# Optimization experiments

Measured on AMD Instinct MI355X. Metric: run time of the kernel, lower is better.

The kernel has to match this reference:

```python
import math
import jax, jax.numpy as jnp
from jax import lax
import numpy as np

D_MODEL = 1024
BATCH = 8
SEQ = 8192
DEPTH = 4
DEC_BATCH = 4
DEC_SEQ = 4096

D_GROUP = 512
N_MIXERS = 3
D_MIX = N_MIXERS * D_GROUP
D_FF = 2816
EPS = 1e-6
CONV_W = 4
CONV_LEFT = CONV_W // 2
CONV_RIGHT = CONV_W - 1 - CONV_LEFT
LRU_BLOCKS = 8
LRU_BLOCK = D_GROUP // LRU_BLOCKS
LRU_C = 8.0
SSD_HEADS = 8
SSD_HEAD_DIM = D_GROUP // SSD_HEADS
SSD_STATE = 64
SSD_GROUPS = 2
SSD_HPG = SSD_HEADS // SSD_GROUPS
SSD_CHUNK = 128
SSD_XBC = D_GROUP + 2 * SSD_GROUPS * SSD_STATE
RET_HEADS = 4
RET_HEAD_DIM = D_GROUP // RET_HEADS
RET_CHUNK = 128
ROPE_BASE = 10000.0
PROJ_SIZES = (D_GROUP, D_GROUP, D_GROUP, SSD_XBC, 2 * SSD_HEADS, D_GROUP, D_GROUP, D_GROUP, D_GROUP)
D_PROJ = 7 * D_GROUP + SSD_XBC + 2 * SSD_HEADS


def _rmsnorm(x, w):
    xf = x.astype(jnp.float32)
    xf = xf * lax.rsqrt(jnp.mean(xf * xf, axis=-1, keepdims=True) + EPS)
    return (xf * w.astype(jnp.float32)).astype(x.dtype)


def _swiglu(x, w_gu, w_down):
    g, u = jnp.split(x @ w_gu, 2, axis=-1)
    return (jax.nn.silu(g) * u) @ w_down


def _centred_dwconv(x, w, b):
    s = x.shape[1]
    xp = jnp.pad(x, ((0, 0), (CONV_LEFT, CONV_RIGHT), (0, 0)))
    out = b
    for tap in range(CONV_W):
        out = out + xp[:, tap:tap + s] * w[tap]
    return out


def _linear_scan(a, b, reverse):
    def combine(e1, e2):
        a1, b1 = e1
        a2, b2 = e2
        return a1 * a2, a2 * b1 + b2
    return lax.associative_scan(combine, (a, b), reverse=reverse, axis=1)[1]


def _rglru_group(xb, gate, conv_w, conv_b, w_a, b_a, w_i, b_i, lam):
    f32 = jnp.float32
    bsz, s, _ = xb.shape
    xc = _centred_dwconv(xb, conv_w, conv_b).astype(f32)
    xblk = xc.reshape(bsz, s, LRU_BLOCKS, LRU_BLOCK)
    h_sum = jnp.zeros_like(xc)
    for d, rev in ((0, False), (1, True)):
        r = jax.nn.sigmoid(jnp.einsum('bsni,nij->bsnj', xblk, w_a[d].astype(f32)).reshape(bsz, s, D_GROUP) + b_a[d].astype(f32))
        i = jax.nn.sigmoid(jnp.einsum('bsni,nij->bsnj', xblk, w_i[d].astype(f32)).reshape(bsz, s, D_GROUP) + b_i[d].astype(f32))
        log_a = -LRU_C * r * jax.nn.softplus(-lam[d].astype(f32))
        u = jnp.sqrt(-jnp.expm1(2.0 * log_a)) * (i * xc)
        h_sum = h_sum + _linear_scan(jnp.exp(log_a), u, rev)
    return h_sum * jax.nn.gelu(gate.astype(f32))


def _ssd_chunked(x, dt, a, bm, cm):
    bsz, s, h, p = x.shape
    L = SSD_CHUNK
    nc = s // L
    x = x.reshape(bsz, nc, L, SSD_GROUPS, SSD_HPG, p)
    dt = dt.reshape(bsz, nc, L, SSD_GROUPS, SSD_HPG)
    bm = bm.reshape(bsz, nc, L, SSD_GROUPS, SSD_STATE)
    cm = cm.reshape(bsz, nc, L, SSD_GROUPS, SSD_STATE)
    acum = jnp.cumsum(dt * a.reshape(SSD_GROUPS, SSD_HPG), axis=2)
    acum_t = jnp.moveaxis(acum, 2, -1)
    dt_t = jnp.moveaxis(dt, 2, -1)
    tril = jnp.tril(jnp.ones((L, L), dtype=bool))
    seg = acum_t[..., :, None] - acum_t[..., None, :]
    decay = jnp.exp(jnp.where(tril, seg, -jnp.inf))
    cb = jnp.einsum('bcign,bcjgn->bcgij', cm, bm)
    w = cb[:, :, :, None] * decay * dt_t[..., None, :]
    y_diag = jnp.einsum('bcgkij,bcjgkp->bcigkp', w, x)
    decay_states = jnp.exp(acum_t[..., -1:] - acum_t) * dt_t
    states = jnp.einsum('bcgkl,bclgn,bclgkp->bcgkpn', decay_states, bm, x)
    chunk_decay = jnp.exp(acum_t[..., -1])

    def step(carry, inp):
        st, ad = inp
        return carry * ad[..., None, None] + st, carry

    init = jnp.zeros((bsz, SSD_GROUPS, SSD_HPG, p, SSD_STATE), x.dtype)
    _, prev = lax.scan(step, init, (jnp.moveaxis(states, 1, 0), jnp.moveaxis(chunk_decay, 1, 0)))
    prev = jnp.moveaxis(prev, 0, 1)
    y_off = jnp.einsum('bclgn,bcgkpn,bcgkl->bclgkp', cm, prev, jnp.exp(acum_t))
    return (y_diag + y_off).reshape(bsz, s, h, p)


def _ssd_group(z, xbc, dt_raw, conv_w, conv_b, dt_bias, a_log, d_skip, norm_w):
    f32 = jnp.float32
    bsz, s, _ = xbc.shape
    nbc = SSD_GROUPS * SSD_STATE
    xbc = jax.nn.silu(_centred_dwconv(xbc, conv_w, conv_b).astype(f32))
    xs = xbc[..., :D_GROUP].reshape(bsz, s, SSD_HEADS, SSD_HEAD_DIM)
    bm = xbc[..., D_GROUP:D_GROUP + nbc].reshape(bsz, s, SSD_GROUPS, SSD_STATE)
    cm = xbc[..., D_GROUP + nbc:].reshape(bsz, s, SSD_GROUPS, SSD_STATE)
    dt = jax.nn.softplus(dt_raw.astype(f32).reshape(bsz, s, 2, SSD_HEADS) + dt_bias.astype(f32))
    a = -jnp.exp(a_log.astype(f32))
    flip = lambda t: jnp.flip(t, axis=1)
    y_f = _ssd_chunked(xs, dt[:, :, 0], a[0], bm, cm)
    y_b = flip(_ssd_chunked(flip(xs), flip(dt[:, :, 1]), a[1], flip(bm), flip(cm)))
    y = (y_f + y_b + d_skip.astype(f32)[:, None] * xs).reshape(bsz, s, D_GROUP)
    y = y * jax.nn.silu(z.astype(f32))
    y = y * lax.rsqrt(jnp.mean(y * y, axis=-1, keepdims=True) + EPS)
    return y * norm_w.astype(f32)


def _rope(t):
    s, d = t.shape[1], t.shape[-1]
    inv_freq = 1.0 / (ROPE_BASE ** (jnp.arange(0, d, 2, dtype=jnp.float32) / d))
    ang = jnp.arange(s, dtype=jnp.float32)[:, None] * inv_freq[None, :]
    cos = jnp.cos(ang)[None, :, None, :]
    sin = jnp.sin(ang)[None, :, None, :]
    t1, t2 = jnp.split(t, 2, axis=-1)
    return jnp.concatenate([t1 * cos - t2 * sin, t1 * sin + t2 * cos], axis=-1)


def _retention_group(q, k, v, g, norm_w):
    f32 = jnp.float32
    bsz, s, _ = q.shape
    L = RET_CHUNK
    nc = s // L
    shp = (bsz, s, RET_HEADS, RET_HEAD_DIM)
    cshp = (bsz, nc, L, RET_HEADS, RET_HEAD_DIM)
    q = _rope(q.astype(f32).reshape(shp)).reshape(cshp)
    k = (_rope(k.astype(f32).reshape(shp)) * RET_HEAD_DIM ** -0.5).reshape(cshp)
    v = v.astype(f32).reshape(cshp)
    log_gamma = jnp.log1p(-jnp.exp2(-5.0 - jnp.arange(RET_HEADS, dtype=f32)))
    pos = jnp.arange(L, dtype=f32)
    d_intra = jnp.exp(log_gamma[:, None, None] * jnp.abs(pos[:, None] - pos[None, :]))
    scores = jnp.einsum('bcihd,bcjhd->bchij', q, k) * d_intra
    y = jnp.einsum('bchij,bcjhe->bcihe', scores, v)
    kv_f = jnp.einsum('bclhd,bclhe,hl->bchde', k, v, jnp.exp(log_gamma[:, None] * (L - 1.0 - pos)[None]))
    kv_b = jnp.einsum('bclhd,bclhe,hl->bchde', k, v, jnp.exp(log_gamma[:, None] * pos[None]))
    cdec = jnp.exp(log_gamma * L)[:, None, None]

    def step(carry, kv):
        return carry * cdec + kv, carry

    init = jnp.zeros((bsz, RET_HEADS, RET_HEAD_DIM, RET_HEAD_DIM), f32)
    _, r_f = lax.scan(step, init, jnp.moveaxis(kv_f, 1, 0))
    _, r_b = lax.scan(step, init, jnp.moveaxis(kv_b, 1, 0), reverse=True)
    r_f = jnp.moveaxis(r_f, 0, 1)
    r_b = jnp.moveaxis(r_b, 0, 1)
    y = y + jnp.einsum('bclhd,bchde,hl->bclhe', q, r_f, jnp.exp(log_gamma[:, None] * (pos + 1.0)[None]))
    y = y + jnp.einsum('bclhd,bchde,hl->bclhe', q, r_b, jnp.exp(log_gamma[:, None] * (L - pos)[None]))
    y = y.reshape(shp)
    mu = jnp.mean(y, axis=-1, keepdims=True)
    var = jnp.mean(jnp.square(y - mu), axis=-1, keepdims=True)
    y = ((y - mu) * lax.rsqrt(var + EPS)).reshape(bsz, s, D_GROUP) * norm_w.astype(f32)
    return y * jax.nn.silu(g.astype(f32))


def _mixer(xn, l, p):
    offsets = [int(o) for o in np.cumsum(PROJ_SIZES)[:-1]]
    (lru_x, lru_gate, ssd_z, ssd_xbc, ssd_dt, ret_q, ret_k, ret_v, ret_g) = jnp.split(xn @ p['w_in'][l], offsets, axis=-1)
    y_lru = _rglru_group(lru_x, lru_gate, p['lru_conv_w'][l], p['lru_conv_b'][l], p['lru_w_a'][l], p['lru_b_a'][l], p['lru_w_i'][l], p['lru_b_i'][l], p['lru_lam'][l])
    y_ssd = _ssd_group(ssd_z, ssd_xbc, ssd_dt, p['ssd_conv_w'][l], p['ssd_conv_b'][l], p['ssd_dt_bias'][l], p['ssd_a_log'][l], p['ssd_d'][l], p['ssd_norm'][l])
    y_ret = _retention_group(ret_q, ret_k, ret_v, ret_g, p['ret_norm'][l])
    y = jnp.concatenate([y_lru, y_ssd, y_ret], axis=-1).astype(xn.dtype)
    return y @ p['w_out'][l]


def _trunk(x, p):
    for l in range(DEPTH):
        x = x + 0.5 * _swiglu(_rmsnorm(x, p['ffn1_norm'][l]), p['ffn1_w_gu'][l], p['ffn1_w_down'][l])
        x = x + _mixer(_rmsnorm(x, p['mix_norm'][l]), l, p)
        x = x + 0.5 * _swiglu(_rmsnorm(x, p['ffn2_norm'][l]), p['ffn2_w_gu'][l], p['ffn2_w_down'][l])
    return _rmsnorm(x, p['final_norm'])


def setup_inputs(seed: int = 0) -> dict:
    key = jax.random.key(seed)
    ks = jax.random.split(key, 26)
    f32 = jnp.float32

    def nrm(k, shape, scale):
        return jax.random.normal(k, shape, f32) * scale

    def gain(k, shape):
        return 1.0 + 0.02 * jax.random.normal(k, shape, f32)

    u = jax.random.uniform(ks[13], (DEPTH, 2, D_GROUP), f32, 0.9, 0.999)
    a0 = u ** (1.0 / LRU_C)
    dt0 = jnp.exp(jax.random.uniform(ks[16], (DEPTH, 2, SSD_HEADS), f32, math.log(1e-3), math.log(1e-1)))
    return {
        'x_prompt': jax.random.normal(ks[0], (BATCH, SEQ, D_MODEL), f32),
        'x_sample': jax.random.normal(ks[1], (DEC_BATCH, DEC_SEQ, D_MODEL), f32),
        'ffn1_norm': gain(ks[2], (DEPTH, D_MODEL)),
        'ffn1_w_gu': nrm(ks[3], (DEPTH, D_MODEL, 2 * D_FF), D_MODEL ** -0.5),
        'ffn1_w_down': nrm(ks[4], (DEPTH, D_FF, D_MODEL), D_FF ** -0.5),
        'mix_norm': gain(ks[5], (DEPTH, D_MODEL)),
        'w_in': nrm(ks[6], (DEPTH, D_MODEL, D_PROJ), D_MODEL ** -0.5),
        'lru_conv_w': nrm(ks[7], (DEPTH, CONV_W, D_GROUP), CONV_W ** -0.5),
        'lru_conv_b': nrm(ks[8], (DEPTH, D_GROUP), 0.02),
        'lru_w_a': nrm(ks[9], (DEPTH, 2, LRU_BLOCKS, LRU_BLOCK, LRU_BLOCK), LRU_BLOCK ** -0.5),
        'lru_b_a': nrm(ks[10], (DEPTH, 2, D_GROUP), 0.02),
        'lru_w_i': nrm(ks[11], (DEPTH, 2, LRU_BLOCKS, LRU_BLOCK, LRU_BLOCK), LRU_BLOCK ** -0.5),
        'lru_b_i': nrm(ks[12], (DEPTH, 2, D_GROUP), 0.02),
        'lru_lam': jnp.log(a0) - jnp.log1p(-a0),
        'ssd_conv_w': nrm(ks[14], (DEPTH, CONV_W, SSD_XBC), CONV_W ** -0.5),
        'ssd_conv_b': nrm(ks[15], (DEPTH, SSD_XBC), 0.02),
        'ssd_dt_bias': dt0 + jnp.log(-jnp.expm1(-dt0)),
        'ssd_a_log': jnp.log(jax.random.uniform(ks[17], (DEPTH, 2, SSD_HEADS), f32, 1.0, 16.0)),
        'ssd_d': gain(ks[18], (DEPTH, SSD_HEADS)),
# ... rest of the reference not shown
```

## Files before the change

kernel.hip:

```cpp
#include <hip/hip_runtime.h>
#include <hip/hip_cooperative_groups.h>
#include <cstdio>
#include <cstdint>
namespace cg = cooperative_groups;
namespace pg8 {
#define PG8_LAS __attribute__((address_space(3)))
typedef unsigned short bf16_t;
typedef short bf16x8 __attribute__((ext_vector_type(8)));
typedef float f32x4 __attribute__((ext_vector_type(4)));
typedef unsigned u32x4 __attribute__((ext_vector_type(4)));
constexpr int BM = 256, BK = 64, HALF = 128, HTB = HALF * BK * 2  , STAGE_BYTES = 8 * HTB, NXCD = 8, WGM = 8;

__host__ __device__ __forceinline__ int lds_byte(int r, int c) { const int st = (r >> 4) * 2 + (c >> 5), rr = r & 15, cc = c & 31, ob = rr * 64 + cc * 2; return st * 1024 + (ob ^ (((ob >> 9) & 1) << 5)); }
__host__ __device__ __forceinline__ void stage_rc(int b, int& R, int& C) { const int st = b / 1024, sb = b % 1024, swz = sb ^ (((sb >> 9) & 1) << 5); R = (st >> 1) * 16 + swz / 64; C = (st & 1) * 32 + (swz % 64) / 2; }
__host__ __device__ __forceinline__ int perm32(int rho) { const int n = rho >> 4, i = rho & 15; return 8 * (i >> 2) + 4 * n + (i & 3); }

struct Unit { int pm, pn; };
struct Gemm { const bf16_t* A; const bf16_t* Bt; int M, N, K; };

struct StaticOrder {
    int nM, nN, nwg, G, c;
    __host__ __device__ void init(int M, int N, int G_, int c_) { nM = M / BM; nN = N / BM; nwg = nM * nN; G = G_; c = c_; }
    __host__ __device__ bool next(int i, Unit& u) const {
        const long L = (long)i * G + c; if (L >= nwg) return false;
// ... 84 lines not shown
            PG8_LDB(B1, 0, 1); PG8_STAGE(PG8_SB(0, 0), b2, voffB);
            PG8_BAR; PG8_WAIT_L(0); PG8_MMA(0, 1, At, B1); PG8_BAR;
            PG8_LDA(At, 0, 1); PG8_STAGE(PG8_SA(0, 0), a2, voffA);
            PG8_BAR; PG8_WAIT_L(0); PG8_MMA(1, 0, At, B0); PG8_BAR; PG8_SCHED;
            PG8_STAGE(PG8_SB(0, 1), b2 + hstep, voffB);
            PG8_WAIT_V(6); PG8_BAR; PG8_MMA(1, 1, At, B1); PG8_BAR;
            PG8_LDB(B0, 1, 0); PG8_SCHED; PG8_LDA(At, 1, 0); PG8_STAGE(PG8_SA(0, 1), a2 + hstep, voffA);
            PG8_WAIT_L(8); PG8_BAR; PG8_WAIT_L(0); PG8_MMA(0, 0, At, B0); PG8_BAR; PG8_SCHED;
            PG8_LDB(B1, 1, 1); PG8_STAGE(PG8_SB(1, 0), b3, voffB);
            PG8_BAR; PG8_WAIT_L(0); PG8_MMA(0, 1, At, B1); PG8_BAR;
            PG8_LDA(At, 1, 1); PG8_STAGE(PG8_SA(1, 0), a3, voffA);
            PG8_BAR; PG8_WAIT_L(0); PG8_MMA(1, 0, At, B0); PG8_BAR; PG8_SCHED;
            PG8_STAGE(PG8_SB(1, 1), b3 + hstep, voffB);
            PG8_WAIT_V(6); PG8_BAR; PG8_MMA(1, 1, At, B1); PG8_BAR;
            }
        }
        if constexpr (ALIGN_EPI) { if (wr == 0) PG8_BAR; }
        if constexpr (!Epi::AFTER_DRAIN) { E(acc, cur, wr, wc, fr, fq); S.done(cur); }
        if (!has_next) break;
#pragma unroll
        for (int a = 0; a < 2; ++a)
#pragma unroll
            for (int b = 0; b < 2; ++b)
#pragma unroll
                for (int m = 0; m < 4; ++m)
#pragma unroll
                    for (int n = 0; n < 2; ++n) acc[a][b][m][n] = (f32x4){0.f, 0.f, 0.f, 0.f};
        cur = nxt; cA = nA; cB = nB; ++ui;
        if constexpr (ALIGN_EPI) { if (wr == 1) PG8_BAR; }
    }
    PG8_WAIT_V(0);
    if constexpr (!ALIGN_EPI) { if (wr == 0) PG8_BAR; }
    PG8_BAR;
    if constexpr (Epi::AFTER_DRAIN) { E.fused(acc, cur, wr, wc, fr, fq, lds, wid, lane); S.done(cur); }
#undef PG8_SA
#undef PG8_SB
#undef PG8_STAGE
#undef PG8_LDA
#undef PG8_LDB
#undef PG8_MMA
#undef PG8_WAIT_V
#undef PG8_WAIT_L
#undef PG8_BAR
#undef PG8_SCHED
}
}
#ifndef PG8_SP2
#define PG8_SP2 true
#endif
#ifndef PG8_ALIGN
#define PG8_ALIGN true
#endif

#define LAS __attribute__((address_space(3)))
typedef unsigned short bf16;
typedef float f32x4 __attribute__((ext_vector_type(4)));
typedef float f32x8 __attribute__((ext_vector_type(8)));
typedef short bf16x8 __attribute__((ext_vector_type(8)));
typedef unsigned u32x4 __attribute__((ext_vector_type(4)));
typedef unsigned u32x2 __attribute__((ext_vector_type(2)));

constexpr int DM = 1024, DFF = 2816, NGU = 5632, NIN = 4608, NMIX = 1536, NLAYER = 4;
constexpr int TT = 81920, THALF = 40960, PLD = NIN  , YLD = NMIX;
constexpr int W_IN_SRC = 4368;
constexpr float EPSN = 1e-6f;
constexpr int PC_LRUX = 0, PC_GATE = 512, PC_Z = 1024, PC_XBC = 1536, PC_Q = 2304, PC_K = 2816, PC_V = 3328, PC_G = 3840, PC_DT = 4352;

constexpr size_t al256(size_t x) { return (x + 255) & ~(size_t)255; }
constexpr size_t SZ_WGU = (size_t)NGU * DM * 2, SZ_WD = (size_t)DM * DFF * 2, SZ_WIN = (size_t)NIN * DM * 2, SZ_WOUT = (size_t)DM * NMIX * 2;
constexpr size_t WS_WGU1 = 0;
constexpr size_t WS_WD1 = WS_WGU1 + NLAYER * SZ_WGU;
constexpr size_t WS_WIN = WS_WD1 + NLAYER * SZ_WD;
constexpr size_t WS_WOUT = WS_WIN + NLAYER * SZ_WIN;
constexpr size_t WS_WGU2 = WS_WOUT + NLAYER * SZ_WOUT;
constexpr size_t WS_WD2 = WS_WGU2 + NLAYER * SZ_WGU;
constexpr size_t WS_XB = al256(WS_WD2 + NLAYER * SZ_WD);
constexpr size_t WS_SSQ = al256(WS_XB + (size_t)TT * DM * 2);
constexpr size_t WS_ROPE = al256(WS_SSQ + (size_t)TT * 16 * 4);
constexpr size_t WS_BIG = al256(WS_ROPE + (size_t)8192 * 64 * 4 * 2);
constexpr size_t WS_PROJ = WS_BIG;
constexpr size_t WS_Y = al256(WS_PROJ + (size_t)THALF * PLD * 2);
constexpr size_t WS_YB = al256(WS_Y + (size_t)THALF * YLD * 2);
constexpr size_t WS_CXB = al256(WS_YB + (size_t)THALF * YLD * 2);
constexpr size_t WS_END1 = al256(WS_CXB + (size_t)THALF * 768 * 2);
constexpr size_t WS_H = WS_BIG;
constexpr size_t WS_END2 = al256(WS_H + (size_t)TT * DFF * 2);
constexpr size_t WS_NEED = WS_END1 > WS_END2 ? WS_END1 : WS_END2;

constexpr int LDS_BYTES = 147456;

__device__ __forceinline__ float bflo(unsigned w) { return __builtin_bit_cast(float, w << 16); }
__device__ __forceinline__ float bfhi(unsigned w) { return __builtin_bit_cast(float, w & 0xffff0000u); }
__device__ __forceinline__ float bf2f(bf16 b) { return __builtin_bit_cast(float, (unsigned)b << 16); }
__device__ __forceinline__ bf16 f2bf(float f) { unsigned u = __builtin_bit_cast(unsigned, f); return (bf16)((u + 0x7fffu + ((u >> 16) & 1u)) >> 16); }
__device__ __forceinline__ unsigned pk2(float lo, float hi) { return pg8::cvt_pk_bf16(lo, hi); }
__device__ __forceinline__ f32x8 unpack8(u32x4 w) { f32x8 o; o[0] = bflo(w.x); o[1] = bfhi(w.x); o[2] = bflo(w.y); o[3] = bfhi(w.y); o[4] = bflo(w.z); o[5] = bfhi(w.z); o[6] = bflo(w.w); o[7] = bfhi(w.w); return o; }
__device__ __forceinline__ u32x4 pack8(f32x8 v) { u32x4 w; w.x = pk2(v[0], v[1]); w.y = pk2(v[2], v[3]); w.z = pk2(v[4], v[5]); w.w = pk2(v[6], v[7]); return w; }
__device__ __forceinline__ f32x8 ld8f(const float* p) { const f32x4 a = *(const f32x4*)p, b = *(const f32x4*)(p + 4); f32x8 o; o[0] = a[0]; o[1] = a[1]; o[2] = a[2]; o[3] = a[3]; o[4] = b[0]; o[5] = b[1]; o[6] = b[2]; o[7] = b[3]; return o; }
__device__ __forceinline__ float sigm(float x) { return __builtin_amdgcn_rcpf(1.0f + __expf(-x)); }
__device__ __forceinline__ float siluf(float x) { return x * sigm(x); }
__device__ __forceinline__ float softplusf(float x) { return fmaxf(x, 0.f) + log1pf(__expf(-fabsf(x))); }
__device__ __forceinline__ float gelu_tanh(float x) { const float y = 0.7978845608028654f * (x + 0.044715f * x * x * x); const float t = 1.0f - 2.0f * __builtin_amdgcn_rcpf(1.0f + __expf(2.0f * y)); return 0.5f * x * (1.0f + t); }
__device__ __forceinline__ float wave_sum(float v) {
#pragma unroll
    for (int o = 1; o < 64; o <<= 1) v += __shfl_xor(v, o);
    return v;
}
__device__ __forceinline__ float row_rs(const float* ssq, size_t row) {
    const f32x4 a = *(const f32x4*)(ssq + row * 16), b = *(const f32x4*)(ssq + row * 16 + 4), c = *(const f32x4*)(ssq + row * 16 + 8), d = *(const f32x4*)(ssq + row * 16 + 12);
    const float s = ((a[0] + a[1]) + (a[2] + a[3])) + ((b[0] + b[1]) + (b[2] + b[3])) + ((c[0] + c[1]) + (c[2] + c[3])) + ((d[0] + d[1]) + (d[2] + d[3]));
    return rsqrtf(s * (1.0f / DM) + EPSN);
}
__device__ __forceinline__ int launder_tid() { int t = threadIdx.x; asm volatile("" : "+v"(t)); return t; }
#define MFMA16(a, b, c) __builtin_amdgcn_mfma_f32_16x16x32_bf16((a), (b), (c), 0, 0, 0)
__device__ __forceinline__ bf16x8 ldfrag(const LAS bf16* p) { return *(const LAS bf16x8*)p; }

struct EpiGU {
    static constexpr bool PERM = true, AFTER_DRAIN = false;
    bf16* H; const float* ssq;
    __device__ __forceinline__ void operator()(const pg8::f32x4 (&acc)[2][2][4][2], const pg8::Unit& u, int wr, int wc, int fr, int fq) const {
        const int row0 = u.pm * 256 + wr * 64 + fr, col0 = u.pn * 128 + wc * 32 + 8 * fq;
#pragma unroll
        for (int ai = 0; ai < 2; ++ai)
#pragma unroll
            for (int m = 0; m < 4; ++m) {
                const size_t row = (size_t)(row0 + ai * 128 + m * 16);
                const float rs = row_rs(ssq, row);
                const pg8::f32x4 g0 = acc[ai][0][m][0] * rs, g1 = acc[ai][0][m][1] * rs, u0 = acc[ai][1][m][0] * rs, u1 = acc[ai][1][m][1] * rs;
                u32x4 w;
                w.x = pk2(siluf(g0[0]) * u0[0], siluf(g0[1]) * u0[1]); w.y = pk2(siluf(g0[2]) * u0[2], siluf(g0[3]) * u0[3]);
                w.z = pk2(siluf(g1[0]) * u1[0], siluf(g1[1]) * u1[1]); w.w = pk2(siluf(g1[2]) * u1[2], siluf(g1[3]) * u1[3]);
                *(u32x4*)(H + row * DFF + col0) = w;
                asm volatile("" ::: "memory");
            }
    }
};
struct EpiProj {
    static constexpr bool PERM = true, AFTER_DRAIN = false;
    bf16* P; const float* ssq; int row_off; const float* rcos; const float* rsin;
    __device__ __forceinline__ void operator()(const pg8::f32x4 (&acc)[2][2][4][2], const pg8::Unit& u, int wr, int wc, int fr, int fq) const {
        const int row0 = u.pm * 256 + wr * 64 + fr, col0 = u.pn * 256 + wc * 32 + 8 * fq;
        if (u.pn >= 9 && u.pn <= 12) {
            const float ksc = u.pn >= 11 ? 0.08838834764831845f : 1.0f;
            const int d0 = 32 * (wc & 1) + 8 * fq, colr = u.pn * 256 + 128 * (wc >> 1) + d0;
#pragma unroll
            for (int ai = 0; ai < 2; ++ai)
#pragma unroll
                for (int m = 0; m < 4; ++m) {
                    const size_t row = (size_t)(row0 + ai * 128 + m * 16);
                    const int gr = (int)row + row_off, pos = gr < 65536 ? (gr & 8191) : (gr & 4095);
                    const float rs = row_rs(ssq, (size_t)gr) * ksc;
                    u32x4 w1, w2;
#pragma unroll
                    for (int n = 0; n < 2; ++n) {
                        const pg8::f32x4 cs = *(const pg8::f32x4*)(rcos + (size_t)pos * 64 + d0 + 4 * n), sn = *(const pg8::f32x4*)(rsin + (size_t)pos * 64 + d0 + 4 * n);
                        const pg8::f32x4 t1 = acc[ai][0][m][n] * rs, t2 = acc[ai][1][m][n] * rs;
                        const pg8::f32x4 o1 = t1 * cs - t2 * sn, o2 = t1 * sn + t2 * cs;
                        if (n == 0) { w1.x = pk2(o1[0], o1[1]); w1.y = pk2(o1[2], o1[3]); w2.x = pk2(o2[0], o2[1]); w2.y = pk2(o2[2], o2[3]); }
                        else { w1.z = pk2(o1[0], o1[1]); w1.w = pk2(o1[2], o1[3]); w2.z = pk2(o2[0], o2[1]); w2.w = pk2(o2[2], o2[3]); }
                    }
                    *(u32x4*)(P + row * PLD + colr) = w1; *(u32x4*)(P + row * PLD + colr + 64) = w2;
                    asm volatile("" ::: "memory");
                }
            return;
        }
#pragma unroll
        for (int ai = 0; ai < 2; ++ai)
// ... 369 lines not shown
            for (int ct = 0; ct < 8; ++ct) {
                f32x4 a = (f32x4){0.f, 0.f, 0.f, 0.f};
#pragma unroll
                for (int ks = 0; ks < 2; ++ks) a = MFMA16(ldfrag(WT + (16 * ct + fr) * LDX + 32 * ks + 8 * fq), xf[ks], a);
                Gt[ct] = a;
            }
#pragma unroll
            for (int ct = 0; ct < 4; ++ct) {
                const int c0 = 16 * ct + 4 * fq;
                const f32x4 ba = *(const LAS f32x4*)(BA + c0), bi = *(const LAS f32x4*)(BI + c0), sp = *(const LAS f32x4*)(SP + c0);
                const u32x2 xw = *(const LAS u32x2*)(XCB + t * LDX + c0);
                const float xv[4] = {bflo(xw.x), bfhi(xw.x), bflo(xw.y), bfhi(xw.y)};
                f32x4 av, uv;
#pragma unroll
                for (int e = 0; e < 4; ++e) {
                    const float r = sigm(Gt[ct][e] + ba[e]), ig = sigm(Gt[ct + 4][e] + bi[e]);
                    const float la = -r * sp[e];
                    const float a = __expf(la);
                    av[e] = a;
                    uv[e] = sqrtf(fmaxf((1.0f - a) * (1.0f + a), 0.f)) * ig * xv[e];
                }
                *(LAS f32x4*)(AA + t * 64 + c0) = av; *(LAS f32x4*)(UU + t * 64 + c0) = uv;
            }
        }
        __syncthreads();
        {
            const int ch = tid & 63, seg = tid >> 6;
            float Pp = 1.f, h = 0.f;
#pragma unroll
            for (int k = 0; k < 16; ++k) { const int o = seg * 16 + k, tt = dir ? 127 - o : o; const float a = AA[tt * 64 + ch], u = UU[tt * 64 + ch]; h = a * h + u; Pp *= a; }
            AGG[(seg * 64 + ch) * 2] = Pp; AGG[(seg * 64 + ch) * 2 + 1] = h;
            __syncthreads();
            float cin = CARRY[(c & 1) * 64 + ch];
            for (int s = 0; s < seg; ++s) cin = AGG[(s * 64 + ch) * 2] * cin + AGG[(s * 64 + ch) * 2 + 1];
            h = cin;
            bf16* yo = yout + (size_t)lrow0 * YLD + 64 * nb + ch;
#pragma unroll
            for (int k = 0; k < 16; ++k) { const int o = seg * 16 + k, tt = dir ? 127 - o : o; const float a = AA[tt * 64 + ch], u = UU[tt * 64 + ch]; h = a * h + u; yo[(size_t)tt * YLD] = f2bf(h); }
            if (seg == 7) CARRY[((c + 1) & 1) * 64 + ch] = next_reset ? 0.f : h;
        }
    }
#undef LRU_LOAD
    __syncthreads();
}

__device__ __forceinline__ void conv_prepass(const bf16* proj, bf16* cxb, const float* cw, const float* cb, int sub, int bx, int G) {
    const int tid = launder_tid();
    for (int id = bx * 512 + tid; id < 96 * (THALF / 32); id += G * 512) {
        const int cgp = id % 96, seg = id / 96, xc = 8 * cgp;
        const int row0 = seg * 32, gv = sub * 5 + (row0 >> 13), seqlen = gv < 8 ? 8192 : 4096, posb = row0 % seqlen;
#pragma unroll 1
        for (int blk = 0; blk < 4; ++blk) {
            const int r0 = row0 + 8 * blk, p0 = posb + 8 * blk;
            u32x4 raw[11];
#pragma unroll
            for (int r = 0; r < 11; ++r) { const int s_ = p0 - 2 + r; raw[r] = (u32x4){0u, 0u, 0u, 0u}; if (s_ >= 0 && s_ < seqlen) raw[r] = *(const u32x4*)(proj + (size_t)(r0 - 2 + r) * PLD + PC_XBC + xc); }
#pragma unroll
            for (int hc = 0; hc < 2; ++hc) {
                const int cl = xc + 4 * hc;
                const f32x4 w0 = *(const f32x4*)(cw + 0 * 768 + cl), w1 = *(const f32x4*)(cw + 1 * 768 + cl), w2 = *(const f32x4*)(cw + 2 * 768 + cl), w3 = *(const f32x4*)(cw + 3 * 768 + cl), bb = *(const f32x4*)(cb + cl);
                f32x4 ring[4] = {bb, bb, bb, bb};
#pragma unroll
                for (int r = 0; r < 11; ++r) {
                    const unsigned xa = raw[r][2 * hc], xb = raw[r][2 * hc + 1];
                    const f32x4 x = (f32x4){bflo(xa), bfhi(xa), bflo(xb), bfhi(xb)};
                    if (r <= 7) ring[r & 3] += w0 * x;
                    if (r >= 1 && r <= 8) ring[(r - 1) & 3] += w1 * x;
                    if (r >= 2 && r <= 9) ring[(r - 2) & 3] += w2 * x;
                    if (r >= 3) {
                        const int od = r - 3;
                        f32x4 t = ring[od & 3] + w3 * x;
                        ring[od & 3] = bb;
#pragma unroll
                        for (int e = 0; e < 4; ++e) t[e] = siluf(t[e]);
                        u32x2 pk; pk.x = pk2(t[0], t[1]); pk.y = pk2(t[2], t[3]);
                        *(u32x2*)(cxb + (size_t)(r0 + od) * 768 + cl) = pk;
                    }
                }
            }
        }
    }
}

__global__ void __launch_bounds__(512, 2) mega_fwd(Args args) {
    extern __shared__ __attribute__((aligned(16))) unsigned char lds_raw[];
    LAS unsigned char* lds = (LAS unsigned char*)lds_raw;
    cg::grid_group grid = cg::this_grid();
#define GRID_SYNC() do { asm volatile("s_waitcnt vmcnt(0) lgkmcnt(0)" ::: "memory"); __syncthreads(); grid.sync(); } while (0)
    const int wid = __builtin_amdgcn_readfirstlane(launder_tid() >> 6), G = gridDim.x, bx = blockIdx.x;
    unsigned char* ws; float* X;
    { KArgsPtr KA0 = kargs(); ws = KA0->ws; X = KA0->out; }
    bf16* XB = (bf16*)(ws + WS_XB); float* SSQ = (float*)(ws + WS_SSQ);
    float* RCOS = (float*)(ws + WS_ROPE); float* RSIN = RCOS + 8192 * 64;
    bf16* PROJ = (bf16*)(ws + WS_PROJ); bf16* YF = (bf16*)(ws + WS_Y); bf16* YBK = (bf16*)(ws + WS_YB); bf16* HB = (bf16*)(ws + WS_H);
    const int gw = bx * 8 + wid, NGW = G * 8;

    {
        KArgsPtr KA = kargs();
        const int tid = launder_tid(), lane = tid & 63;
        LAS float* scr = (LAS float*)(lds + wid * 16384);
        constexpr int I_GU = (DM / 64) * (NGU / 32), I_D = (DFF / 64) * (DM / 32), I_IN = (DM / 64) * (NIN / 32), I_OUT = (NMIX / 64) * (DM / 32);
        constexpr int I_LAYER = 2 * I_GU + 2 * I_D + I_IN + I_OUT;
        for (int it = gw; it < NLAYER * I_LAYER; it += NGW) {
            const int l = it / I_LAYER; int r = it % I_LAYER;
            if (r < I_GU) { transpose_item(KA->in[3] + (size_t)l * DM * NGU, DM, NGU, NGU, KA->in[2] + l * DM, (bf16*)(ws + WS_WGU1 + l * SZ_WGU), 1, r, lane, scr); continue; } r -= I_GU;
            if (r < I_GU) { transpose_item(KA->in[23] + (size_t)l * DM * NGU, DM, NGU, NGU, KA->in[22] + l * DM, (bf16*)(ws + WS_WGU2 + l * SZ_WGU), 1, r, lane, scr); continue; } r -= I_GU;
            if (r < I_D) { transpose_item(KA->in[4] + (size_t)l * DFF * DM, DFF, DM, DM, nullptr, (bf16*)(ws + WS_WD1 + l * SZ_WD), 0, r, lane, scr); continue; } r -= I_D;
            if (r < I_D) { transpose_item(KA->in[24] + (size_t)l * DFF * DM, DFF, DM, DM, nullptr, (bf16*)(ws + WS_WD2 + l * SZ_WD), 0, r, lane, scr); continue; } r -= I_D;
            if (r < I_IN) { transpose_item(KA->in[6] + (size_t)l * DM * W_IN_SRC, DM, W_IN_SRC, NIN, KA->in[5] + l * DM, (bf16*)(ws + WS_WIN + l * SZ_WIN), 2, r, lane, scr); continue; } r -= I_IN;
            transpose_item(KA->in[21] + (size_t)l * NMIX * DM, NMIX, DM, DM, nullptr, (bf16*)(ws + WS_WOUT + l * SZ_WOUT), 0, r, lane, scr);
        }
        for (int m = gw; m < TT; m += NGW) {
            const float* src = m < 65536 ? KA->in[0] + (size_t)m * DM : KA->in[1] + (size_t)(m - 65536) * DM;
            float s = 0.f;
#pragma unroll
            for (int j = 0; j < 4; ++j) {
                const f32x4 v = *(const f32x4*)(src + 256 * j + 4 * lane);
                *(f32x4*)(X + (size_t)m * DM + 256 * j + 4 * lane) = v;
                u32x2 w; w.x = pk2(v[0], v[1]); w.y = pk2(v[2], v[3]);
                *(u32x2*)(XB + (size_t)m * DM + 256 * j + 4 * lane) = w;
                s += (v[0] * v[0] + v[1] * v[1]) + (v[2] * v[2] + v[3] * v[3]);
            }
            s = wave_sum(s);
            if (lane < 16) SSQ[(size_t)m * 16 + lane] = lane == 0 ? s : 0.f;
        }
        for (int i = bx * 512 + tid; i < 8192 * 64; i += G * 512) {
            const int pos = i >> 6, f = i & 63;
            const float inv = 1.0f / powf(10000.0f, (float)(2 * f) / 128.0f);
            const float ang = (float)pos * inv;
            RCOS[i] = cosf(ang); RSIN[i] = sinf(ang);
        }
    }
    GRID_SYNC();

    for (int l = 0; l < NLAYER; ++l) {
        for (int st = 0; st < 3; ++st) {
            const int nsub = st == 1 ? 2 : 1;
            for (int sub = 0; sub < nsub; ++sub) {
                if (st != 1) {
                    const bf16* Wgu = (const bf16*)(ws + (st == 0 ? WS_WGU1 : WS_WGU2) + l * SZ_WGU);
                    pg8::Gemm g{XB, Wgu, TT, NGU, DM}; pg8::StaticOrder S; S.init(TT, NGU, G, bx);
                    EpiGU E{HB, SSQ};
#ifndef NO_GU
                    pg8::gemm_phase<EpiGU, pg8::StaticOrder, PG8_ALIGN, PG8_SP2>(lds, g, S, E);
#endif
                } else {
                    const bf16* Win = (const bf16*)(ws + WS_WIN + l * SZ_WIN);
                    pg8::Gemm g{XB + (size_t)sub * THALF * DM, Win, THALF, NIN, DM}; pg8::StaticOrder S; S.init(THALF, NIN, G, bx);
                    EpiProj E{PROJ, SSQ, sub * THALF, RCOS, RSIN};
#ifndef NO_PROJ
                    pg8::gemm_phase<EpiProj, pg8::StaticOrder, PG8_ALIGN, PG8_SP2>(lds, g, S, E);
#endif
                }
                GRID_SYNC();
                if (st == 1) {
                    bf16* CXB = (bf16*)(ws + WS_CXB);
                    { KArgsPtr KA = kargs(); conv_prepass(PROJ, CXB, KA->in[14] + (size_t)l * 4 * 768, KA->in[15] + l * 768, sub, bx, G); }
                    GRID_SYNC();
                    for (int item = bx; item < 200; item += G) {
                        KArgsPtr KA = kargs();
                        if (item < 40) {
                            const int vloc = item >> 3, hd = (item & 7) >> 1, dir = item & 1;
#ifndef NO_RET
                            ret_item(lds, PROJ, dir ? YBK : YF, sub * 5 + vloc, vloc, hd, dir);
#endif
                        } else if (item < 120) {
                            const int q = item - 40, vloc = q >> 4, hh = (q & 15) >> 1, dir = q & 1;
#ifndef NO_SSD
                            ssd_item(lds, PROJ, CXB, dir ? YBK : YF, KA->in[16] + l * 16, KA->in[17] + l * 16, KA->in[18] + l * 8,
                                     sub * 5 + vloc, vloc, hh, dir);
#endif
                        } else {
                            const int q = item - 120, vloc = q >> 4, nb = (q & 15) >> 1, dir = q & 1;
#ifndef NO_LRU
                            lru_item(lds, PROJ, dir ? YBK : YF, KA->in[7] + (size_t)l * 4 * 512, KA->in[8] + l * 512, KA->in[9] + (size_t)l * 2 * 8 * 64 * 64, KA->in[10] + l * 1024,
                                     KA->in[11] + (size_t)l * 2 * 8 * 64 * 64, KA->in[12] + l * 1024, KA->in[13] + l * 1024, sub * 5 + vloc, vloc, nb, dir);
#endif
                        }
                    }
                    GRID_SYNC();
                    {
                        KArgsPtr KA = kargs();
                        const int tid = launder_tid(), lane = tid & 63;
                        const float* ssd_norm = KA->in[19] + l * 512; const float* ret_norm = KA->in[20] + l * 512;
                        const f32x8 nw_s = ld8f(ssd_norm + 8 * lane), nw_r = ld8f(ret_norm + 8 * lane);
                        for (int row = gw; row < THALF; row += NGW) {
                            bf16* yr = YF + (size_t)row * YLD; const bf16* yb = YBK + (size_t)row * YLD; const bf16* pr = PROJ + (size_t)row * PLD;
                            {
                                const f32x8 a = unpack8(*(const u32x4*)(yr + 8 * lane)), b = unpack8(*(const u32x4*)(yb + 8 * lane)), gt = unpack8(*(const u32x4*)(pr + PC_GATE + 8 * lane));
                                f32x8 o;
#pragma unroll
                                for (int e = 0; e < 8; ++e) o[e] = (a[e] + b[e]) * gelu_tanh(gt[e]);
                                *(u32x4*)(yr + 8 * lane) = pack8(o);
                            }
                            {
                                const f32x8 a = unpack8(*(const u32x4*)(yr + 512 + 8 * lane)), b = unpack8(*(const u32x4*)(yb + 512 + 8 * lane)), z = unpack8(*(const u32x4*)(pr + PC_Z + 8 * lane));
                                f32x8 v; float ss = 0.f;
#pragma unroll
                                for (int e = 0; e < 8; ++e) { v[e] = (a[e] + b[e]) * siluf(z[e]); ss += v[e] * v[e]; }
                                ss = wave_sum(ss);
                                const float rs = rsqrtf(ss * (1.0f / 512.0f) + EPSN);
                                *(u32x4*)(yr + 512 + 8 * lane) = pack8(v * rs * nw_s);
                            }
                            {
                                const f32x8 a = unpack8(*(const u32x4*)(yr + 1024 + 8 * lane)), b = unpack8(*(const u32x4*)(yb + 1024 + 8 * lane)), gg = unpack8(*(const u32x4*)(pr + PC_G + 8 * lane));
                                f32x8 v = a + b; float s1 = 0.f;
#pragma unroll
                                for (int e = 0; e < 8; ++e) s1 += v[e];
                                s1 += __shfl_xor(s1, 1); s1 += __shfl_xor(s1, 2); s1 += __shfl_xor(s1, 4); s1 += __shfl_xor(s1, 8);
                                const float mu = s1 * (1.0f / 128.0f); float s2 = 0.f;
#pragma unroll
                                for (int e = 0; e < 8; ++e) { v[e] -= mu; s2 += v[e] * v[e]; }
                                s2 += __shfl_xor(s2, 1); s2 += __shfl_xor(s2, 2); s2 += __shfl_xor(s2, 4); s2 += __shfl_xor(s2, 8);
                                const float rs = rsqrtf(s2 * (1.0f / 128.0f) + EPSN);
                                f32x8 o;
#pragma unroll
                                for (int e = 0; e < 8; ++e) o[e] = v[e] * rs * nw_r[e] * siluf(gg[e]);
                                *(u32x4*)(yr + 1024 + 8 * lane) = pack8(o);
                            }
                        }
                    }
                    GRID_SYNC();
                }
                {
                    pg8::Gemm g; float coef; int roff;
                    if (st != 1) { g = pg8::Gemm{HB, (const bf16*)(ws + (st == 0 ? WS_WD1 : WS_WD2) + l * SZ_WD), TT, DM, DFF}; coef = 0.5f; roff = 0; }
                    else { g = pg8::Gemm{YF, (const bf16*)(ws + WS_WOUT + l * SZ_WOUT), THALF, DM, NMIX}; coef = 1.0f; roff = sub * THALF; }
                    pg8::StaticOrder S; S.init(g.M, g.N, G, bx);
                    EpiRes E{X, XB, SSQ, coef, roff};
#ifndef NO_RES
                    pg8::gemm_phase<EpiRes, pg8::StaticOrder, PG8_ALIGN, PG8_SP2>(lds, g, S, E);
#endif
                }
                GRID_SYNC();
            }
        }
    }
    {
        KArgsPtr KA = kargs();
        const int tid = launder_tid(), lane = tid & 63;
        const float* fw = KA->in[25];
        for (int m = gw; m < TT; m += NGW) {
            const float rs = row_rs(SSQ, (size_t)m);
#pragma unroll
            for (int j = 0; j < 4; ++j) {
                float* p = X + (size_t)m * DM + 256 * j + 4 * lane;
                const f32x4 v = *(const f32x4*)p, w = *(const f32x4*)(fw + 256 * j + 4 * lane);
                *(f32x4*)p = v * rs * w;
            }
        }
    }
}

extern "C" void kernel_launch(void* const* d_in, const int* in_sizes, int n_in, void* d_out, int out_size, void* d_ws, size_t ws_size, hipStream_t stream) {
    static int grid = 0;
    if (grid == 0) {
        if (n_in != 26 || out_size != TT * DM || ws_size < WS_NEED) { fprintf(stderr, "kernel_launch: unexpected problem (n_in %d, out %d, ws %zu, need %zu)\n", n_in, out_size, ws_size, (size_t)WS_NEED); grid = -1; return; }
        int dev = 0, cus = 0, per_cu = 0;
        if (hipGetDevice(&dev) != hipSuccess || hipDeviceGetAttribute(&cus, hipDeviceAttributeMultiprocessorCount, dev) != hipSuccess) { grid = -1; return; }
        if (hipFuncSetAttribute((const void*)mega_fwd, hipFuncAttributeMaxDynamicSharedMemorySize, LDS_BYTES) != hipSuccess) { fprintf(stderr, "kernel_launch: hipFuncSetAttribute failed\n"); grid = -1; return; }
        if (hipOccupancyMaxActiveBlocksPerMultiprocessor(&per_cu, (const void*)mega_fwd, 512, LDS_BYTES) != hipSuccess || per_cu < 1) { fprintf(stderr, "kernel_launch: occupancy query says %d\n", per_cu); per_cu = 1; }
        (void)hipGetLastError();
        grid = cus;
    }
    if (grid < 0) return;
    Args a{};
    for (int i = 0; i < 26; ++i) a.in[i] = (const float*)d_in[i];
    a.out = (float*)d_out; a.ws = (unsigned char*)d_ws;
    void* kargs[] = {&a};
    hipError_t e = hipLaunchCooperativeKernel((const void*)mega_fwd, dim3(grid), dim3(512), kargs, LDS_BYTES, stream);
    if (e != hipSuccess) fprintf(stderr, "kernel_launch: cooperative launch failed: %s (grid %d)\n", hipGetErrorString(e), grid);
}
```

Baseline: 22.19 ms.

## Replace cooperative grid.sync with hierarchical per-XCD atomic barrier

Adds a two-level grid barrier in workspace memory. Blocks first arrive on a per-XCD counter, then one representative per XCD arrives on a top-level counter. This replaces cooperative-groups grid.sync for all in-loop phase boundaries, keeping grid.sync only for the initial setup sync. It aims to cut the cost of many grid-wide syncs, at the price of a memset per launch, spin-with-timeout logic, and correctness risk if the fences or counters are wrong.

```diff
diff --git a/kernel.hip b/kernel.hip
--- a/kernel.hip
+++ b/kernel.hip
@@ -190,7 +190,8 @@
 constexpr size_t WS_Y = al256(WS_PROJ + (size_t)THALF * PLD * 2);
 constexpr size_t WS_YB = al256(WS_Y + (size_t)THALF * YLD * 2);
 constexpr size_t WS_CXB = al256(WS_YB + (size_t)THALF * YLD * 2);
-constexpr size_t WS_END1 = al256(WS_CXB + (size_t)THALF * 768 * 2);
+constexpr size_t WS_BAR = al256(WS_CXB + (size_t)THALF * 768 * 2);
+constexpr size_t WS_END1 = al256(WS_BAR + 16384);
 constexpr size_t WS_H = WS_BIG;
 constexpr size_t WS_END2 = al256(WS_H + (size_t)TT * DFF * 2);
 constexpr size_t WS_NEED = WS_END1 > WS_END2 ? WS_END1 : WS_END2;
@@ -726,11 +727,85 @@
     }
 }
 
+#define XB_TMO      128
+#define XB_XCNT(j)  (256  + 64 * (j))
+#define XB_XSUB(j)  (1280 + 64 * (j))
+#define XB_XGEN(j)  (2304 + 64 * (j))
+#define XB_TOP      3328
+#define XB_TOPGEN   3392
+#define XCD_BAR_WORDS 3456
+#define XB_SPIN_CAP (1u << 18)
+
+__device__ __forceinline__ unsigned xb_ld(unsigned* p)              { return __hip_atomic_load(p, __ATOMIC_RELAXED, __HIP_MEMORY_SCOPE_AGENT); }
+__device__ __forceinline__ unsigned xb_add(unsigned* p, unsigned v) { return __hip_atomic_fetch_add(p, v, __ATOMIC_RELAXED, __HIP_MEMORY_SCOPE_AGENT); }
+__device__ __forceinline__ unsigned xb_xcc_id() { return (unsigned)__builtin_amdgcn_s_getreg((3 << 11) | 20) & 0xFu; }
+#define XB_SPIN(cond, bar) do { unsigned _sp = 0; while (cond) { __builtin_amdgcn_s_sleep(1); \
+    if ((++_sp & 255u) == 0u) { if (xb_ld(&(bar)[XB_TMO])) break; if (_sp > XB_SPIN_CAP) { atomicAdd(&(bar)[XB_TMO], 1u); break; } } } } while (0)
+
+struct XcdBarrier {
+    unsigned* bar; unsigned x;
+    volatile LAS unsigned* st;
+};
+
+__device__ __forceinline__ XcdBarrier xcd_barrier_post(unsigned* bar, volatile LAS unsigned* st) {
+    XcdBarrier b; b.bar = bar; b.x = xb_xcc_id(); b.st = st;
+    if (threadIdx.x == 0) (void)xb_add(&bar[XB_XCNT(b.x)], 1u);
+    return b;
+}
+__device__ __forceinline__ void xcd_barrier_complete(unsigned* bar, unsigned x, unsigned& nloc, unsigned& nx) {
+    const unsigned G = gridDim.x * gridDim.y * gridDim.z;
+    unsigned sum, cnt, mine, sp = 0u;
+    for (;;) {
+        sum = 0u; cnt = 0u; mine = 0u;
+#pragma unroll
+        for (unsigned j = 0; j < 16; ++j) { const unsigned c = xb_ld(&bar[XB_XCNT(j)]); sum += c; cnt += (c > 0u) ? 1u : 0u; mine = (j == x) ? c : mine; }
+        if (sum == G) break;
+        __builtin_amdgcn_s_sleep(1);
+        if ((++sp & 255u) == 0u) { if (xb_ld(&bar[XB_TMO])) break; if (sp > XB_SPIN_CAP) { atomicAdd(&bar[XB_TMO], 1u); break; } }
+    }
+    nloc = mine > 0u ? mine : 1u; nx = cnt > 0u ? cnt : 1u;
+}
+
+__device__ __forceinline__ void xcd_barrier(const XcdBarrier& b) {
+    asm volatile("s_waitcnt vmcnt(0)" ::: "memory");
+    __syncthreads();
+    if (threadIdx.x == 0) {
+        unsigned* bar = b.bar;
+        __builtin_amdgcn_s_waitcnt(0);
+        unsigned nloc = b.st[0], nx = b.st[1];
+        if (nloc == 0u) { xcd_barrier_complete(bar, b.x, nloc, nx); b.st[0] = nloc; b.st[1] = nx; }
+        const unsigned old = xb_add(&bar[XB_XSUB(b.x)], 1u);
+        const unsigned gen = old / nloc;
+        if (old + 1u == (gen + 1u) * nloc) {
+            __builtin_amdgcn_fence(__ATOMIC_RELEASE, "agent");
+            asm volatile("s_waitcnt vmcnt(0)" ::: "memory");
+            const unsigned og = xb_add(&bar[XB_TOP], 1u);
+            const unsigned tg = og / nx;
+            if (og + 1u == (tg + 1u) * nx) xb_add(&bar[XB_TOPGEN], 1u);
+            else XB_SPIN(xb_ld(&bar[XB_TOPGEN]) == tg, bar);
+            __builtin_amdgcn_fence(__ATOMIC_ACQUIRE, "agent");
+            xb_add(&bar[XB_XGEN(b.x)], 1u);
+            asm volatile("s_waitcnt vmcnt(0)" ::: "memory");
+        } else {
+            XB_SPIN(xb_ld(&bar[XB_XGEN(b.x)]) == gen, bar);
+            __builtin_amdgcn_fence(__ATOMIC_ACQUIRE, "agent");
+            asm volatile("s_waitcnt vmcnt(0)" ::: "memory");
+        }
+    }
+    __syncthreads();
+}
+
+
 __global__ void __launch_bounds__(512, 2) mega_fwd(Args args) {
     extern __shared__ __attribute__((aligned(16))) unsigned char lds_raw[];
     LAS unsigned char* lds = (LAS unsigned char*)lds_raw;
     cg::grid_group grid = cg::this_grid();
-#define GRID_SYNC() do { asm volatile("s_waitcnt vmcnt(0) lgkmcnt(0)" ::: "memory"); __syncthreads(); grid.sync(); } while (0)
+#define CG_SYNC() do { asm volatile("s_waitcnt vmcnt(0) lgkmcnt(0)" ::: "memory"); __syncthreads(); grid.sync(); } while (0)
+    volatile LAS unsigned* xb_st = (volatile LAS unsigned*)((LAS unsigned char*)lds_raw + LDS_BYTES - 64);
+    if (threadIdx.x == 0) { xb_st[0] = 0u; xb_st[1] = 0u; }
+    __syncthreads();
+    const XcdBarrier xbar = xcd_barrier_post((unsigned*)(kargs()->ws + WS_BAR), xb_st);
+#define GRID_SYNC() xcd_barrier(xbar)
     const int wid = __builtin_amdgcn_readfirstlane(launder_tid() >> 6), G = gridDim.x, bx = blockIdx.x;
     unsigned char* ws; float* X;
     { KArgsPtr KA0 = kargs(); ws = KA0->ws; X = KA0->out; }
@@ -775,7 +850,7 @@
             RCOS[i] = cosf(ang); RSIN[i] = sinf(ang);
         }
     }
-    GRID_SYNC();
+    CG_SYNC();
 
     for (int l = 0; l < NLAYER; ++l) {
         for (int st = 0; st < 3; ++st) {
@@ -911,6 +986,7 @@
     Args a{};
     for (int i = 0; i < 26; ++i) a.in[i] = (const float*)d_in[i];
     a.out = (float*)d_out; a.ws = (unsigned char*)d_ws;
+    if (hipMemsetAsync((unsigned char*)d_ws + WS_BAR, 0, 16384, stream) != hipSuccess) { fprintf(stderr, "kernel_launch: hipMemsetAsync of the barrier words failed\n"); return; }
     void* kargs[] = {&a};
     hipError_t e = hipLaunchCooperativeKernel((const void*)mega_fwd, dim3(grid), dim3(512), kargs, LDS_BYTES, stream);
     if (e != hipSuccess) fprintf(stderr, "kernel_launch: cooperative launch failed: %s (grid %d)\n", hipGetErrorString(e), grid);
```

Result: faster. 21.34 ms (-3.8%).
